# Optimization experiments

Hardware: AMD Instinct MI355X
Metric: run time of the kernel (lower is better)

## Reference

```python
import math
import jax, jax.numpy as jnp
from jax import lax

D_MODEL = 1024
BATCH = 32
SEQ = 2048
DEPTH = 2

GRID_W = 64
CTX_LEN = 256
MIX_W = D_MODEL
D_FF = 4 * D_MODEL
N_EVEN = (DEPTH + 1) // 2
N_ODD = DEPTH // 2
DEEPNORM_ALPHA = (2.0 * DEPTH) ** 0.25
DEEPNORM_BETA = (8.0 * DEPTH) ** -0.25
LN_EPS = 1e-5
N_MOD = 6

HY_W = MIX_W // 2
HY_SHORT = 3
HY_BANDS = 16
HY_PE_DIM = 2 * HY_BANDS + 1
HY_FFN = 64
HY_DECAY_MIN = -math.log(1e-2) / 1.5
HY_DECAY_MAX = -math.log(1e-2) / 0.3

HEAD_DIM = 64
SWA_HEADS = (MIX_W - HY_W) // HEAD_DIM
SWA_KV_HEADS = 2
SWA_GROUP = SWA_HEADS // SWA_KV_HEADS
WINDOW = 128
SWA_BLOCK = 128
ROPE_BASE = 10000.0

E_HY_COLS = 3 * HY_W
E_Q_COLS = SWA_HEADS * HEAD_DIM
E_KV_COLS = SWA_KV_HEADS * HEAD_DIM
E_IN_COLS = E_HY_COLS + E_Q_COLS + 2 * E_KV_COLS

RW_HEAD = 64
RW_W = MIX_W // 2
RW_HEADS = RW_W // RW_HEAD
RW_DECAY_LORA = 64
RW_AAA_LORA = 64
RW_GATE_LORA = 128
RW_GN_EPS = 64e-5
RW_COLS = 3 * RW_W + 2 * RW_DECAY_LORA + 2 * RW_AAA_LORA + RW_GATE_LORA

DN_HEAD = 128
DN_W = MIX_W - RW_W
DN_HEADS = DN_W // DN_HEAD
DN_SHORT = 3
DN_CHUNK = 64
DN_COLS = 4 * DN_W + 4 * DN_HEADS
O_IN_COLS = RW_COLS + DN_COLS


F32 = jnp.float32


def layer_norm(x, g, b):
    xf = x.astype(F32)
    mu = jnp.mean(xf, -1, keepdims=True)
    var = jnp.mean(jnp.square(xf - mu), -1, keepdims=True)
    return ((xf - mu) * lax.rsqrt(var + LN_EPS) * g + b).astype(x.dtype)


def l2_normalize(t, eps=1e-6):
    tf = t.astype(F32)
    return tf * lax.rsqrt(jnp.sum(tf * tf, -1, keepdims=True) + eps)


def centred_conv(u, w):
    width = w.shape[0]
    pad = width // 2
    L = u.shape[1]
    up = jnp.pad(u, ((0, 0), (pad, pad), (0, 0)))
    out = up[:, 0:L] * w[0]
    for j in range(1, width):
        out = out + up[:, j:j + L] * w[j]
    return out


def sq_relu_mlp(h, w1, w2):
    return jnp.square(jax.nn.relu(h @ w1)) @ w2


def hyena_filters(L, w1, b1, w2, b2, freq, w3, decay):
    t = jnp.arange(L, dtype=F32)
    t_norm = t / max(L - 1, 1)
    bands = jnp.linspace(1e-4, HY_BANDS - 1, HY_BANDS, dtype=F32)
    ang = 2.0 * math.pi * t[:, None] * bands[None, :] / L
    pe = jnp.concatenate([t_norm[:, None], jnp.cos(ang), -jnp.sin(ang)], axis=-1)
    h = jnp.sin(freq * (pe @ w1 + b1))
    h = jnp.sin(freq * (h @ w2 + b2))
    h = (h @ w3) * jnp.exp(-t_norm[:, None] * jnp.abs(decay))
    return h[:, :HY_W], h[:, HY_W:]


def bidir_long_conv(u, h_fwd, h_bwd, bias):
    L = u.shape[1]
    k = jnp.concatenate([h_fwd, jnp.zeros_like(h_fwd[:1]), h_bwd[:0:-1]], axis=0)
    uf = jnp.fft.rfft(u.astype(F32), n=2 * L, axis=1)
    kf = jnp.fft.rfft(k.astype(F32), n=2 * L, axis=0)
    y = jnp.fft.irfft(uf * kf[None], n=2 * L, axis=1)[:, :L]
    return (y + u.astype(F32) * bias).astype(u.dtype)


def hyena_mixer(p, conv_w, w1, b1, w2, b2, freq, w3, decay, bias):
    z = centred_conv(p, conv_w)
    x0, x1, v = jnp.split(z, 3, axis=-1)
    h_f, h_b = hyena_filters(p.shape[1], w1, b1, w2, b2, freq, w3, decay)
    return x0 * bidir_long_conv(x1 * v, h_f, h_b, bias)


def axial_rope(t):
    L = t.shape[1]
    pos = jnp.arange(L, dtype=jnp.int32)
    half = HEAD_DIM // 2
    quarter = half // 2
    inv_freq = ROPE_BASE ** (-jnp.arange(quarter, dtype=F32) / quarter)
    tf = t.astype(F32)

    def rot(u, p):
        ang = p.astype(F32)[:, None] * inv_freq[None, :]
        cos = jnp.cos(ang)[None, :, None, :]
        sin = jnp.sin(ang)[None, :, None, :]
        u1, u2 = u[..., :quarter], u[..., quarter:]
        return jnp.concatenate([u1 * cos - u2 * sin, u1 * sin + u2 * cos], axis=-1)

    out = jnp.concatenate([rot(tf[..., :half], pos // GRID_W), rot(tf[..., half:], pos % GRID_W)], axis=-1)
    return out.astype(t.dtype)


def sink_softmax(s, sink):
    sk = sink.astype(F32)[None, :, :, None, None]
    m = jnp.maximum(jnp.max(s, -1, keepdims=True), sk)
    p = jnp.exp(s - m)
    return p / (jnp.sum(p, -1, keepdims=True) + jnp.exp(sk - m))


def windowed_attention_latent(q, k, v, kc, vc, sink):
    bsz, L = q.shape[0], q.shape[1]
    n_blk = L // SWA_BLOCK
    span = SWA_BLOCK + 2 * WINDOW
    scale = HEAD_DIM ** -0.5
    kp = jnp.pad(k, ((0, 0), (WINDOW, WINDOW), (0, 0), (0, 0)))
    vp = jnp.pad(v, ((0, 0), (WINDOW, WINDOW), (0, 0), (0, 0)))

    def one_block(b):
        start = b * SWA_BLOCK
        qb = lax.dynamic_slice_in_dim(q, start, SWA_BLOCK, axis=1)
        kb = lax.dynamic_slice_in_dim(kp, start, span, axis=1)
        vb = lax.dynamic_slice_in_dim(vp, start, span, axis=1)
        qpos = start + jnp.arange(SWA_BLOCK)
        kpos = start - WINDOW + jnp.arange(span)
        ok = (jnp.abs(qpos[:, None] - kpos[None, :]) <= WINDOW) & (kpos[None, :] >= 0) & (kpos[None, :] < L)
        s_loc = jnp.einsum('bqhgd,bkhd->bhgqk', qb, kb).astype(F32) * scale
        s_loc = jnp.where(ok, s_loc, -jnp.inf)
        s_ctx = jnp.einsum('bqhgd,bchd->bhgqc', qb, kc).astype(F32) * scale
        p = sink_softmax(jnp.concatenate([s_loc, s_ctx], axis=-1), sink).astype(v.dtype)
        return (jnp.einsum('bhgqk,bkhd->bqhgd', p[..., :span], vb)
                + jnp.einsum('bhgqc,bchd->bqhgd', p[..., span:], vc))

    o = lax.map(one_block, jnp.arange(n_blk))
    return jnp.moveaxis(o, 0, 1).reshape(bsz, L, SWA_HEADS * HEAD_DIM)


def context_attention(qc, kc, vc, sink):
    bsz, Lc = qc.shape[0], qc.shape[1]
    s = jnp.einsum('bqhgd,bchd->bhgqc', qc, kc).astype(F32) * (HEAD_DIM ** -0.5)
    p = sink_softmax(s, sink).astype(vc.dtype)
    return jnp.einsum('bhgqc,bchd->bqhgd', p, vc).reshape(bsz, Lc, SWA_HEADS * HEAD_DIM)


def split_swa(p):
    bsz, L = p.shape[0], p.shape[1]
    o1 = E_HY_COLS
    o2 = o1 + E_Q_COLS
    o3 = o2 + E_KV_COLS
    q = p[..., o1:o2].reshape(bsz, L, SWA_HEADS, HEAD_DIM)
    k = p[..., o2:o3].reshape(bsz, L, SWA_KV_HEADS, HEAD_DIM)
    v = p[..., o3:].reshape(bsz, L, SWA_KV_HEADS, HEAD_DIM)
    return q, k, v


def even_mixer(h_lat, h_ctx, w_in, w_out, hy_conv, hy_w1, hy_b1, hy_w2, hy_b2, hy_freq, hy_w3,
               hy_decay, hy_bias, sink, ctx_out):
    bsz, L = h_lat.shape[0], h_lat.shape[1]
    Lc = h_ctx.shape[1]
    p_lat = h_lat @ w_in
    p_ctx = h_ctx @ w_in
    sink_g = sink.reshape(SWA_KV_HEADS, SWA_GROUP)
    q, k, v = split_swa(p_lat)
    qc, kc, vc = split_swa(p_ctx)
    q = axial_rope(q).reshape(bsz, L, SWA_KV_HEADS, SWA_GROUP, HEAD_DIM)
    k = axial_rope(k)
    y_a = hyena_mixer(p_lat[..., :E_HY_COLS], hy_conv, hy_w1, hy_b1, hy_w2, hy_b2, hy_freq, hy_w3,
                      hy_decay, hy_bias)
    y_b = windowed_attention_latent(q, k, v, kc, vc, sink_g)
    y_lat = jnp.concatenate([y_a, y_b], axis=-1) @ w_out
    if not ctx_out:
        return y_lat, None
    yc_a = hyena_mixer(p_ctx[..., :E_HY_COLS], hy_conv, hy_w1, hy_b1, hy_w2, hy_b2, hy_freq, hy_w3,
                       hy_decay, hy_bias)
    yc_b = context_attention(qc.reshape(bsz, Lc, SWA_KV_HEADS, SWA_GROUP, HEAD_DIM), kc, vc, sink_g)
    y_ctx = jnp.concatenate([yc_a, yc_b], axis=-1) @ w_out
    return y_lat, y_ctx


def _heads(t):
    return t.astype(F32).reshape(t.shape[0], t.shape[1], RW_HEADS, RW_HEAD)


def rwkv7_features(p, mu, w0, w2, a0, a2, g2, k_k, k_a):
    bsz, L = p.shape[0], p.shape[1]
    pp = jnp.pad(p, ((0, 0), (1, 1), (0, 0)))
    p = p + mu * (0.5 * (pp[:, :-2] + pp[:, 2:]) - p)
    o1, o2, o3 = RW_W, 2 * RW_W, 3 * RW_W
    o4 = o3 + 2 * RW_DECAY_LORA
    o5 = o4 + 2 * RW_AAA_LORA
    r, k, v = p[..., :o1], p[..., o1:o2], p[..., o2:o3]
    wd = p[..., o3:o4].reshape(bsz, L, 2, RW_DECAY_LORA)
    ad = p[..., o4:o5].reshape(bsz, L, 2, RW_AAA_LORA)
    gd = p[..., o5:]
    w_log = -jax.nn.softplus(-(w0 + jnp.einsum('bldr,drc->bldc', jnp.tanh(wd), w2))) - 0.5
    decay = jnp.exp(-jnp.exp(w_log.astype(F32)))
    a = jax.nn.sigmoid(a0 + jnp.einsum('bldr,drc->bldc', ad, a2))
    g = jax.nn.sigmoid(gd) @ g2
    kk = l2_normalize((k * k_k).reshape(bsz, L, RW_HEADS, RW_HEAD)).reshape(bsz, L, RW_W)
    k_dir = k[:, :, None] * (1.0 + (a - 1.0) * k_a)
    b_dir = kk[:, :, None] * a
    return r, v, g, kk, decay, k_dir, b_dir


def rwkv7_scan(r, decay, k, v, kk, b, s0, reverse):
    def step(S, inp):
        r_t, w_t, k_t, v_t, kk_t, b_t = inp
        sa = jnp.einsum('bhvk,bhk->bhv', S, kk_t)
        S = S * w_t[:, :, None, :] - sa[..., None] * b_t[:, :, None, :] + v_t[..., None] * k_t[:, :, None, :]
        return S, jnp.einsum('bhvk,bhk->bhv', S, r_t)

    xs = tuple(jnp.moveaxis(t, 1, 0) for t in (r, decay, k, v, kk, b))
    S, ys = lax.scan(step, s0, xs, reverse=reverse)
    return jnp.moveaxis(ys, 0, 1), S
# ... rest of the reference not shown
```

## Files before the change

### kernel.hip

```cpp
#include <hip/hip_runtime.h>
#include <hip/hip_cooperative_groups.h>
#include <cstdio>
#include <cstdint>
namespace cg = cooperative_groups;

typedef unsigned short u16;
typedef __attribute__((ext_vector_type(8))) short bf16x8;
typedef __attribute__((ext_vector_type(4))) float f32x4;
typedef __attribute__((ext_vector_type(16))) float f32x16;

#define DEV __device__ __forceinline__

constexpr int NLAT = 65536, NCTX = 8192, NTOK = 73728;
constexpr int PS0 = 2304;
constexpr int PS1 = 4096;
constexpr int DNO = 1920;
constexpr float ALPHA = 1.4142135623730951f;

constexpr size_t OFF_WIN0 = 0;
constexpr size_t OFF_WOUT0 = OFF_WIN0 + (size_t)2304 * 1024 * 2;
constexpr size_t OFF_W1_0 = OFF_WOUT0 + (size_t)1024 * 1024 * 2;
constexpr size_t OFF_W1_1 = OFF_W1_0 + (size_t)4096 * 1024 * 2;
constexpr size_t OFF_W2_0 = OFF_W1_1 + (size_t)4096 * 1024 * 2;
constexpr size_t OFF_W2_1 = OFF_W2_0 + (size_t)4096 * 1024 * 2;
constexpr size_t OFF_WIN1 = OFF_W2_1 + (size_t)4096 * 1024 * 2;
constexpr size_t OFF_WOUT1 = OFF_WIN1 + (size_t)4096 * 1024 * 2;
constexpr size_t OFF_MODV = OFF_WOUT1 + (size_t)1024 * 1024 * 2;
constexpr size_t OFF_KR2048 = OFF_MODV + (size_t)2 * 33 * 6144 * 4;
constexpr size_t OFF_KR256 = OFF_KR2048 + (size_t)512 * 4096 * 2;
constexpr size_t OFF_ROPE = OFF_KR256 + (size_t)512 * 512 * 2;
constexpr size_t OFF_BSUM = OFF_ROPE + 8192;
constexpr size_t OFF_G2T = OFF_BSUM + (size_t)65536 * 16 * 4;
constexpr size_t OFF_BAR = OFF_G2T + (size_t)512 * 128 * 2;
constexpr size_t OFF_X = (size_t)64 << 20;
constexpr size_t OFF_HY = OFF_X + (size_t)NTOK * 1024 * 2;
constexpr size_t OFF_BIG = OFF_HY + (size_t)NTOK * 1024 * 2;
constexpr size_t WS_NEED = OFF_BIG + (size_t)NTOK * 4096 * 2;
static_assert(OFF_BAR + 16384 <= OFF_X, "ws map");
constexpr size_t SO_U = 0;
constexpr size_t SO_X0 = SO_U + (size_t)512 * 32 * 2048 * 2;
constexpr size_t SO_UC = SO_X0 + (size_t)512 * 32 * 2048 * 2;
constexpr size_t SO_X0C = SO_UC + (size_t)512 * 32 * 256 * 2;

struct Params {
  const float *x, *c, *ctx, *c_ctx, *mod_w, *mod_b, *ln_g, *ln_b, *mlp_w1, *mlp_w2, *e_w_in, *e_w_out, *hy_conv,
      *hy_w1, *hy_b1, *hy_w2, *hy_b2, *hy_freq, *hy_w3, *hy_decay, *hy_bias, *attn_sink, *o_w_in, *o_w_out,
      *rw_mu, *rw_w0, *rw_w2, *rw_a0, *rw_a2, *rw_g2, *rw_kk, *rw_ka, *rw_rk, *rw_lnx_g, *rw_lnx_b,
      *dn_conv, *dn_A_log, *dn_dt_bias, *dn_norm_g;
  float* out;
  char* ws;
};

DEV u16 f2bf(float f) { unsigned u = __float_as_uint(f); u += 0x7fffu + ((u >> 16) & 1u); return (u16)(u >> 16); }
DEV float bf2f(u16 h) { return __uint_as_float(((unsigned)h) << 16); }
DEV float bflo(unsigned u) { return __uint_as_float(u << 16); }
DEV float bfhi(unsigned u) { return __uint_as_float(u & 0xffff0000u); }
DEV unsigned pack2(float a, float b) { return (unsigned)f2bf(a) | ((unsigned)f2bf(b) << 16); }
DEV void unpack8(const uint4& v, float* f) {
  f[0] = bflo(v.x); f[1] = bfhi(v.x); f[2] = bflo(v.y); f[3] = bfhi(v.y);
  f[4] = bflo(v.z); f[5] = bfhi(v.z); f[6] = bflo(v.w); f[7] = bfhi(v.w);
}
DEV uint4 pack8(const float* f) {
  uint4 v; v.x = pack2(f[0], f[1]); v.y = pack2(f[2], f[3]); v.z = pack2(f[4], f[5]); v.w = pack2(f[6], f[7]); return v;
}
DEV int modrow(int r) { return r < NLAT ? (r >> 11) : 32; }
DEV float sigm(float x) { return 1.f / (1.f + __expf(-x)); }
DEV float silu(float x) { return x / (1.f + __expf(-x)); }
DEV float softplus(float x) { return fmaxf(x, 0.f) + __logf(1.f + __expf(-fabsf(x))); }
DEV float fast_tanh(float x) { return 1.f - 2.f / (1.f + __expf(2.f * x)); }
DEV float wave_sum(float v) {
#pragma unroll
  for (int o = 32; o > 0; o >>= 1) v += __shfl_xor(v, o, 64);
  return v;
}

extern __shared__ __attribute__((aligned(16))) char dyn_smem[];
#define LAS __attribute__((address_space(3)))
constexpr int HALF_LDS = 65536;
constexpr int HS_OFF = 2 * HALF_LDS;
constexpr int LDS_BYTES = HS_OFF + 256;
#define VTID ((int)(threadIdx.x & 255))
#define VHALF ((int)__builtin_amdgcn_readfirstlane((int)(threadIdx.x >> 8)))
#define VBID ((int)(blockIdx.x * 2 + VHALF))
#define VNB ((int)(gridDim.x * 2))
DEV void hsync() {
  LAS unsigned* cnt = (LAS unsigned*)(dyn_smem + HS_OFF) + VHALF * 16;
  asm volatile("s_waitcnt vmcnt(0) lgkmcnt(0)" ::: "memory");
  unsigned tgt = 0u;
  if ((threadIdx.x & 63) == 0) {
    const unsigned old = __hip_atomic_fetch_add(cnt, 1u, __ATOMIC_RELAXED, __HIP_MEMORY_SCOPE_WORKGROUP);
    tgt = (old & ~3u) + 4u;
  }
  tgt = __builtin_amdgcn_readfirstlane(tgt);
  while (__hip_atomic_load(cnt, __ATOMIC_RELAXED, __HIP_MEMORY_SCOPE_WORKGROUP) < tgt) __builtin_amdgcn_s_sleep(0);
  asm volatile("s_waitcnt lgkmcnt(0)" ::: "memory");
}
#define HSYNC() hsync()

DEV void transpose_tile(const float* __restrict__ src, int K, int N, int Npad, u16* __restrict__ dst, int tile,
                               u16* sm) {
  const int tid = VTID;
  const int ntn = Npad >> 6;
  const int tk = tile / ntn, tn = tile - tk * ntn;
  const int n = tid & 63, kq = tid >> 6;
  const int gn = tn * 64 + n;
#pragma unroll 4
  for (int i = 0; i < 16; ++i) {
    int k = kq + 4 * i;
    float v = (gn < N) ? src[(size_t)(tk * 64 + k) * N + gn] : 0.f;
    sm[n * 66 + k] = f2bf(v);
  }
  HSYNC();
  const int n2 = tid >> 2, q = tid & 3;
  const unsigned* s32 = (const unsigned*)sm + (n2 * 66 + q * 16) / 2;
  uint4 a, b;
  a.x = s32[0]; a.y = s32[1]; a.z = s32[2]; a.w = s32[3];
  b.x = s32[4]; b.y = s32[5]; b.z = s32[6]; b.w = s32[7];
  u16* d = dst + (size_t)(tn * 64 + n2) * K + tk * 64 + q * 16;
  *(uint4*)d = a;
  *(uint4*)(d + 8) = b;
  HSYNC();
}

DEV void modv_item(const Params& p, int it, float* sl) {
  const int tid = VTID;
  const int l = it / 288, rem = it % 288, cc = rem / 3, rg = rem % 3;
  for (int idx = tid; idx < 11 * 1024; idx += 256) {
    int r = rg * 11 + (idx >> 10), k = idx & 1023;
    float cv = (r < 32) ? p.c[r * 1024 + k] : p.c_ctx[k];
    sl[idx] = cv / (1.f + expf(-cv));
  }
  HSYNC();
  const int cl = tid & 63, kg = tid >> 6;
  const int col = cc * 64 + cl;
  float acc[11];
#pragma unroll
  for (int r = 0; r < 11; ++r) acc[r] = 0.f;
  const float* w = p.mod_w + (size_t)l * 1024 * 6144 + (size_t)(kg * 256) * 6144 + col;
#pragma unroll 8
  for (int k = 0; k < 256; ++k) {
    float wv = w[(size_t)k * 6144];
#pragma unroll
    for (int r = 0; r < 11; ++r) acc[r] += sl[r * 1024 + kg * 256 + k] * wv;
  }
  HSYNC();
  float* red = sl;
#pragma unroll
  for (int r = 0; r < 11; ++r) red[(kg * 11 + r) * 64 + cl] = acc[r];
  HSYNC();
  for (int idx = tid; idx < 11 * 64; idx += 256) {
    int r = idx >> 6, c2 = idx & 63;
    float v = red[(0 * 11 + r) * 64 + c2] + red[(1 * 11 + r) * 64 + c2] + red[(2 * 11 + r) * 64 + c2] + red[(3 * 11 + r) * 64 + c2];
    int gcol = cc * 64 + c2;
    ((float*)(p.ws + OFF_MODV))[(size_t)(l * 33 + rg * 11 + r) * 6144 + gcol] = v + p.mod_b[l * 6144 + gcol];
  }
  HSYNC();
}

DEV void filter_item(const Params& p, int it, float* sm) {
  const int L = it < 2048 ? 2048 : 256;
  const int t = it < 2048 ? it : it - 2048;
  u16* R = (u16*)(p.ws + (L == 2048 ? OFF_KR2048 : OFF_KR256));
  float* pe = sm; float* h1 = sm + 64; float* h2 = sm + 128;
  const int tid = VTID;
  const float tn = (float)t / (float)(L - 1);
  if (tid < 33) {
    float v;
    if (tid == 0) v = tn;
    else {
      int i = (tid - 1) & 15;
      double band = 1e-4 + (double)i * ((15.0 - 1e-4) / 15.0);
      double ang = 2.0 * 3.14159265358979323846 * (double)t * band / (double)L;
      v = (tid <= 16) ? (float)cos(ang) : (float)(-sin(ang));
    }
    pe[tid] = v;
  }
  HSYNC();
  if (tid < 64) {
    float acc = p.hy_b1[tid];
#pragma unroll 11
    for (int i = 0; i < 33; ++i) acc += pe[i] * p.hy_w1[i * 64 + tid];
    h1[tid] = sinf(p.hy_freq[tid] * acc);
  }
  HSYNC();
  if (tid < 64) {
    float acc = p.hy_b2[tid];
#pragma unroll 16
    for (int i = 0; i < 64; ++i) acc += h1[i] * p.hy_w2[i * 64 + tid];
    h2[tid] = sinf(p.hy_freq[tid] * acc);
  }
  HSYNC();
#pragma unroll 1
  for (int q = 0; q < 4; ++q) {
    int o = tid + 256 * q;
    float acc = 0.f;
#pragma unroll 16
    for (int i = 0; i < 64; ++i) acc += h2[i] * p.hy_w3[i * 1024 + o];
    float val = acc * expf(-tn * fabsf(p.hy_decay[o]));
    if (o < 512) {
      if (t == 0) val += p.hy_bias[o];
      R[(size_t)o * 2 * L + L - t] = f2bf(val);
    } else {
      int c = o - 512;
      if (t >= 1) R[(size_t)c * 2 * L + L + t] = f2bf(val);
      else R[(size_t)c * 2 * L] = 0;
    }
  }
  HSYNC();
}

DEV void phase_prep(const Params& p, char* smem) {
  constexpr int T_IN0 = 16 * 36, T_OUT = 16 * 16, T_W = 16 * 64;
  constexpr int E0 = T_IN0, E1 = E0 + T_OUT, E2 = E1 + T_W, E3 = E2 + T_W, E4 = E3 + T_W, E5 = E4 + T_W,
                E6 = E5 + T_W, E7 = E6 + T_OUT, E8 = E7 + 576, E9 = E8 + 2304, E10 = E9 + 1, E11 = E10 + 16;
  for (int it = VBID; it < E11; it += VNB) {
    if (it >= E10) transpose_tile(p.rw_g2, 128, 512, 512, (u16*)(p.ws + OFF_G2T), it - E10, (u16*)smem);
    else if (it < E0) transpose_tile(p.e_w_in, 1024, 2304, 2304, (u16*)(p.ws + OFF_WIN0), it, (u16*)smem);
    else if (it < E1) transpose_tile(p.e_w_out, 1024, 1024, 1024, (u16*)(p.ws + OFF_WOUT0), it - E0, (u16*)smem);
    else if (it < E2) transpose_tile(p.mlp_w1, 1024, 4096, 4096, (u16*)(p.ws + OFF_W1_0), it - E1, (u16*)smem);
    else if (it < E3) transpose_tile(p.mlp_w1 + (size_t)1024 * 4096, 1024, 4096, 4096, (u16*)(p.ws + OFF_W1_1), it - E2, (u16*)smem);
    else if (it < E4) transpose_tile(p.mlp_w2, 4096, 1024, 1024, (u16*)(p.ws + OFF_W2_0), it - E3, (u16*)smem);
    else if (it < E5) transpose_tile(p.mlp_w2 + (size_t)1024 * 4096, 4096, 1024, 1024, (u16*)(p.ws + OFF_W2_1), it - E4, (u16*)smem);
    else if (it < E6) transpose_tile(p.o_w_in, 1024, 3984, 4096, (u16*)(p.ws + OFF_WIN1), it - E5, (u16*)smem);
    else if (it < E7) transpose_tile(p.o_w_out, 1024, 1024, 1024, (u16*)(p.ws + OFF_WOUT1), it - E6, (u16*)smem);
    else if (it < E8) modv_item(p, it - E7, (float*)smem);
    else if (it < E9) filter_item(p, it - E8, (float*)smem);
    else {
      float2* tab = (float2*)(p.ws + OFF_ROPE);
      for (int q = 0; q < 4; ++q) {
        int e = VTID * 4 + q;
        int pos = e >> 4, i = e & 15;
        float inv = powf(10000.f, -(float)i / 16.f);
        float ang = (float)pos * inv;
        tab[e] = make_float2(cosf(ang), sinf(ang));
      }
    }
  }
}

DEV void phase_init(const Params& p) {
  const float* mv = (const float*)(p.ws + OFF_MODV);
  u16* X = (u16*)(p.ws + OFF_X);
  u16* HM = (u16*)(p.ws + OFF_HY);
  const size_t total = (size_t)NTOK * 128;
  for (size_t i = (size_t)VBID * 256 + VTID; i < total; i += (size_t)VNB * 256) {
    int r = (int)(i >> 7), c8 = (int)(i & 127) * 8;
    const float* src = r < NLAT ? p.x + (size_t)r * 1024 + c8 : p.ctx + (size_t)(r - NLAT) * 1024 + c8;
    float4 v0 = *(const float4*)src, v1 = *(const float4*)(src + 4);
    const float* m = mv + (size_t)modrow(r) * 6144 + c8;
    float4 h0 = *(const float4*)m, h1 = *(const float4*)(m + 4);
    float4 s0 = *(const float4*)(m + 1024), s1 = *(const float4*)(m + 1028);
    float f[8] = {v0.x, v0.y, v0.z, v0.w, v1.x, v1.y, v1.z, v1.w};
    float sh[8] = {h0.x, h0.y, h0.z, h0.w, h1.x, h1.y, h1.z, h1.w};
    float sc[8] = {s0.x, s0.y, s0.z, s0.w, s1.x, s1.y, s1.z, s1.w};
    float g[8];
#pragma unroll
    for (int j = 0; j < 8; ++j) g[j] = f[j] * (1.f + sc[j]) + sh[j];
    *(uint4*)(X + (size_t)r * 1024 + c8) = pack8(f);
    *(uint4*)(HM + (size_t)r * 1024 + c8) = pack8(g);
  }
}

template <int EPI>
DEV void gemm_phase(const u16* __restrict__ A, int lda, const u16* __restrict__ Bt, int K, int M, int N,
                    u16* __restrict__ C, int ldc, const float* __restrict__ gate, char* smem) {
  const int tid = threadIdx.x, lane = tid & 63, wave = tid >> 6;
  const int wm = wave >> 2, wn = wave & 3;
  const int fr = lane & 15, fq = lane >> 4;
  const int tn = N >> 8, tm = M >> 8, tiles = tm * tn;
  const int nk = K >> 6;
  const int drow = wave * 8 + (lane >> 3);
  const int dchunk = (lane & 7) ^ ((drow >> 1) & 7);
  const size_t lda64 = (size_t)lda * 64, ldb64 = (size_t)K * 64;
  const int sw = fr >> 1;
  const bool xcd_order = (gridDim.x & 7) == 0 && (tm & 31) == 0;
  const int mx = tm >> 3;
  for (int it = blockIdx.x; it < tiles; it += gridDim.x) {
    int tm_i, tn_i;
    if (xcd_order) {
      const int x = it & 7, local = it >> 3;
      const int mg = local / (4 * tn), r = local - mg * 4 * tn;
      tn_i = r >> 2;
      tm_i = x * mx + mg * 4 + (r & 3);
    } else { tm_i = it / tn; tn_i = it - tm_i * tn; }
    const int m0 = tm_i << 8, n0 = tn_i << 8;
    const u16* ag = A + (size_t)(m0 + drow) * lda + dchunk * 8;
    const u16* bg = Bt + (size_t)(n0 + drow) * K + dchunk * 8;
    f32x4 acc[8][4];
#pragma unroll
    for (int i = 0; i < 8; ++i)
#pragma unroll
      for (int j = 0; j < 4; ++j) acc[i][j] = (f32x4){0.f, 0.f, 0.f, 0.f};
#define G_ISSUE(KT, ST)                                                                                  \
  {                                                                                                      \
    const u16* a2 = ag + (KT)*64;                                                                        \
    const u16* b2 = bg + (KT)*64;                                                                        \
    char* la = smem + (ST)*65536 + wave * 1024;                                                          \
    _Pragma("unroll") for (int j = 0; j < 4; ++j) {                                                      \
      __builtin_amdgcn_global_load_lds((const unsigned*)(a2 + j * lda64), (unsigned*)(la + j * 8192), 16, 0, 0);          \
      __builtin_amdgcn_global_load_lds((const unsigned*)(b2 + j * ldb64), (unsigned*)(la + 32768 + j * 8192), 16, 0, 0);  \
    }                                                                                                    \
  }
    G_ISSUE(0, 0)
    for (int kt = 0; kt < nk; ++kt) {
      asm volatile("s_waitcnt vmcnt(0)" ::: "memory");
      __syncthreads();
      if (kt + 1 < nk) G_ISSUE(kt + 1, (kt + 1) & 1)
      const u16* As = (const u16*)(smem + (kt & 1) * 65536);
      const u16* Bs = As + 16384;
#define LDA(i, ks) (*(const bf16x8*)(As + (wm * 128 + (i) * 16 + fr) * 64 + ((((ks) * 4 + fq) ^ sw) * 8)))
#define LDB(j, ks) (*(const bf16x8*)(Bs + (wn * 64 + (j) * 16 + fr) * 64 + ((((ks) * 4 + fq) ^ sw) * 8)))
#define SB __builtin_amdgcn_sched_barrier(0)
#define MFMA_H(R, X0, Y0) acc[R][0] = __builtin_amdgcn_mfma_f32_16x16x32_bf16(X0, Y0, acc[R][0], 0, 0, 0);
#define MFMA_T(R, X0, X1, Y0, Y1, Y2, Y3)                                                  \
  acc[R][1] = __builtin_amdgcn_mfma_f32_16x16x32_bf16(X0, Y1, acc[R][1], 0, 0, 0);         \
  acc[R][2] = __builtin_amdgcn_mfma_f32_16x16x32_bf16(X0, Y2, acc[R][2], 0, 0, 0);         \
  acc[R][3] = __builtin_amdgcn_mfma_f32_16x16x32_bf16(X0, Y3, acc[R][3], 0, 0, 0);         \
  acc[R + 1][0] = __builtin_amdgcn_mfma_f32_16x16x32_bf16(X1, Y0, acc[R + 1][0], 0, 0, 0); \
  acc[R + 1][1] = __builtin_amdgcn_mfma_f32_16x16x32_bf16(X1, Y1, acc[R + 1][1], 0, 0, 0); \
  acc[R + 1][2] = __builtin_amdgcn_mfma_f32_16x16x32_bf16(X1, Y2, acc[R + 1][2], 0, 0, 0); \
  acc[R + 1][3] = __builtin_amdgcn_mfma_f32_16x16x32_bf16(X1, Y3, acc[R + 1][3], 0, 0, 0);
      {
        bf16x8 b0 = LDB(0, 0), b1 = LDB(1, 0), b2 = LDB(2, 0), b3 = LDB(3, 0);
        bf16x8 a0 = LDA(0, 0), a1 = LDA(1, 0);
        bf16x8 n0, n1, c0, c1, c2, c3;
        SB; MFMA_H(0, a0, b0) SB; n0 = LDA(2, 0); n1 = LDA(3, 0); SB; MFMA_T(0, a0, a1, b0, b1, b2, b3) SB;
        MFMA_H(2, n0, b0) SB; a0 = LDA(4, 0); a1 = LDA(5, 0); SB; MFMA_T(2, n0, n1, b0, b1, b2, b3) SB;
        MFMA_H(4, a0, b0) SB; n0 = LDA(6, 0); n1 = LDA(7, 0); SB; MFMA_T(4, a0, a1, b0, b1, b2, b3) SB;
        MFMA_H(6, n0, b0) SB;
        c0 = LDB(0, 1); c1 = LDB(1, 1); c2 = LDB(2, 1); c3 = LDB(3, 1); a0 = LDA(0, 1); a1 = LDA(1, 1);
        SB; MFMA_T(6, n0, n1, b0, b1, b2, b3) SB;
        MFMA_H(0, a0, c0) SB; n0 = LDA(2, 1); n1 = LDA(3, 1); SB; MFMA_T(0, a0, a1, c0, c1, c2, c3) SB;
        MFMA_H(2, n0, c0) SB; a0 = LDA(4, 1); a1 = LDA(5, 1); SB; MFMA_T(2, n0, n1, c0, c1, c2, c3) SB;
        MFMA_H(4, a0, c0) SB; n0 = LDA(6, 1); n1 = LDA(7, 1); SB; MFMA_T(4, a0, a1, c0, c1, c2, c3) SB;
        MFMA_H(6, n0, c0) MFMA_T(6, n0, n1, c0, c1, c2, c3) SB;
      }
#undef LDA
#undef LDB
#undef SB
#undef MFMA_H
#undef MFMA_T
    }
#undef G_ISSUE
    u16* Cs = (u16*)smem;
#pragma unroll 1
    for (int hp = 0; hp < 2; ++hp) {
      __syncthreads();
      if (wm == hp) {
#pragma unroll
        for (int i = 0; i < 8; ++i)
#pragma unroll
          for (int j = 0; j < 4; ++j)
#pragma unroll
            for (int e = 0; e < 4; ++e) {
              float v = acc[i][j][e];
              if (EPI == 1) { v = fmaxf(v, 0.f); v = v * v; }
              Cs[(i * 16 + fq * 4 + e) * 264 + wn * 64 + j * 16 + fr] = f2bf(v);
            }
      }
      __syncthreads();
#pragma unroll 2
      for (int q = 0; q < 8; ++q) {
        const int chunk = tid + q * 512;
        const int row = chunk >> 5, cc = chunk & 31;
        uint4 cv = *(const uint4*)(Cs + row * 264 + cc * 8);
        const int grow = m0 + hp * 128 + row;
        u16* dst = C + (size_t)grow * ldc + n0 + cc * 8;
        if (EPI == 2) {
          float a[8], xo[8], y[8];
          unpack8(cv, a);
          unpack8(*(const uint4*)dst, xo);
          const float* gr = gate + (size_t)modrow(grow) * 6144 + n0 + cc * 8;
          float4 g0 = *(const float4*)gr, g1 = *(const float4*)(gr + 4);
          float gg[8] = {g0.x, g0.y, g0.z, g0.w, g1.x, g1.y, g1.z, g1.w};
#pragma unroll
          for (int j = 0; j < 8; ++j) y[j] = ALPHA * xo[j] + gg[j] * a[j];
          cv = pack8(y);
        }
        *(uint4*)dst = cv;
      }
    }
    __syncthreads();
  }
}

template <bool FINAL>
DEV void ln_phase(const Params& p, int M, const float* __restrict__ g, const float* __restrict__ b,
                         const float* __restrict__ modl  , int shi, int sci) {
  u16* X = (u16*)(p.ws + OFF_X);
  u16* HM = (u16*)(p.ws + OFF_HY);
  const int lane = VTID & 63;
  const int gw = VBID * 4 + (VTID >> 6), nw = VNB * 4;
  uint4 nx0 = make_uint4(0u, 0u, 0u, 0u), nx1 = nx0;
  if (gw < M) {
    nx0 = *(const uint4*)(X + (size_t)gw * 1024 + lane * 8);
    nx1 = *(const uint4*)(X + (size_t)gw * 1024 + 512 + lane * 8);
  }
  for (int row = gw; row < M; row += nw) {
    u16* xr = X + (size_t)row * 1024;
    float f[16];
    unpack8(nx0, f);
    unpack8(nx1, f + 8);
    if (row + nw < M) {
      nx0 = *(const uint4*)(xr + (size_t)nw * 1024 + lane * 8);
      nx1 = *(const uint4*)(xr + (size_t)nw * 1024 + 512 + lane * 8);
    }
    float s = 0.f, q = 0.f;
#pragma unroll
    for (int j = 0; j < 16; ++j) { s += f[j]; q += f[j] * f[j]; }
#pragma unroll
    for (int o = 32; o > 0; o >>= 1) { s += __shfl_xor(s, o, 64); q += __shfl_xor(q, o, 64); }
    const float mu = s * (1.f / 1024.f);
    const float rs = rsqrtf(fmaxf(q * (1.f / 1024.f) - mu * mu, 0.f) + 1e-5f);
#pragma unroll
    for (int j = 0; j < 16; ++j) f[j] -= mu;
#pragma unroll
    for (int hh = 0; hh < 2; ++hh) {
      const int c0 = hh * 512 + lane * 8;
      float y[8];
#pragma unroll
      for (int j = 0; j < 8; ++j) y[j] = f[hh * 8 + j] * rs * g[c0 + j] + b[c0 + j];
      if (FINAL) {
        float* o = p.out + (size_t)row * 1024 + c0;
        *(float4*)o = make_float4(y[0], y[1], y[2], y[3]);
        *(float4*)(o + 4) = make_float4(y[4], y[5], y[6], y[7]);
      } else {
        *(uint4*)(xr + c0) = pack8(y);
        const float* m = modl + (size_t)modrow(row) * 6144;
        float h[8];
#pragma unroll
        for (int j = 0; j < 8; ++j) h[j] = y[j] * (1.f + m[sci * 1024 + c0 + j]) + m[shi * 1024 + c0 + j];
        *(uint4*)(HM + (size_t)row * 1024 + c0) = pack8(h);
      }
    }
  }
}

DEV void hyprep_item(const Params& p, int it, char* smem) {
  u16* su = (u16*)smem;
  u16* sx = su + 64 * 66;
  const u16* P = (const u16*)(p.ws + OFF_BIG);
  const int tid = VTID;
  const int ct = it & 7, st = it >> 3;
  int b, t0, L, rowbase;
  u16 *U, *X0;
  if (st < 1024) { b = st >> 5; t0 = (st & 31) * 64; L = 2048; rowbase = b * 2048;
    U = (u16*)((char*)p.out + SO_U); X0 = (u16*)((char*)p.out + SO_X0); }
  else { int s2 = st - 1024; b = s2 >> 2; t0 = (s2 & 3) * 64; L = 256; rowbase = NLAT + b * 256;
    U = (u16*)((char*)p.out + SO_UC); X0 = (u16*)((char*)p.out + SO_X0C); }
  const int c0 = ct * 64;
  {
    const int t = tid >> 2, cq = tid & 3;
    float z[3][16];
#pragma unroll
    for (int g = 0; g < 3; ++g)
#pragma unroll
      for (int j = 0; j < 16; ++j) z[g][j] = 0.f;
#pragma unroll
    for (int tap = 0; tap < 3; ++tap) {
      const int tt = t0 + t + tap - 1;
      if (tt >= 0 && tt < L) {
#pragma unroll
        for (int g = 0; g < 3; ++g) {
          const int col = g * 512 + c0 + cq * 16;
          const u16* src = P + (size_t)(rowbase + tt) * PS0 + col;
          float f[16];
          unpack8(*(const uint4*)src, f);
          unpack8(*(const uint4*)(src + 8), f + 8);
          const float* w = p.hy_conv + tap * 1536 + col;
#pragma unroll
          for (int j = 0; j < 16; ++j) z[g][j] += f[j] * w[j];
        }
      }
    }
#pragma unroll
    for (int j = 0; j < 16; ++j) {
      su[t * 66 + cq * 16 + j] = f2bf(z[1][j] * z[2][j]);
      sx[t * 66 + cq * 16 + j] = f2bf(z[0][j]);
    }
  }
  HSYNC();
  {
    const int c = tid >> 2, tq = tid & 3;
    unsigned wu[8], wx[8];
#pragma unroll
    for (int j = 0; j < 8; ++j) {
      wu[j] = (unsigned)su[(tq * 16 + 2 * j) * 66 + c] | ((unsigned)su[(tq * 16 + 2 * j + 1) * 66 + c] << 16);
      wx[j] = (unsigned)sx[(tq * 16 + 2 * j) * 66 + c] | ((unsigned)sx[(tq * 16 + 2 * j + 1) * 66 + c] << 16);
    }
    const size_t o = ((size_t)(c0 + c) * 32 + b) * L + t0 + tq * 16;
    *(uint4*)(U + o) = make_uint4(wu[0], wu[1], wu[2], wu[3]);
    *(uint4*)(U + o + 8) = make_uint4(wu[4], wu[5], wu[6], wu[7]);
    *(uint4*)(X0 + o) = make_uint4(wx[0], wx[1], wx[2], wx[3]);
    *(uint4*)(X0 + o + 8) = make_uint4(wx[4], wx[5], wx[6], wx[7]);
  }
  HSYNC();
}

DEV void rope_item(const Params& p, int it) {
  u16* P = (u16*)(p.ws + OFF_BIG);
  const float2* tab = (const float2*)(p.ws + OFF_ROPE);
  const int task = it * 256 + VTID;
  const int row = task / 40, rem = task - row * 40;
  const int head = rem >> 2, pr = rem & 3;
  const int d0 = (pr >> 1) * 32 + (pr & 1) * 8;
  const int t = row & 2047;
  const int posc = (pr >> 1) ? (t & 63) : (t >> 6);
  const int fi0 = (pr & 1) * 8;
  u16* ptr = P + (size_t)row * PS0 + 1536 + head * 64 + d0;
  float u1[8], u2[8], o1[8], o2[8];
  unpack8(*(const uint4*)ptr, u1);
  unpack8(*(const uint4*)(ptr + 16), u2);
#pragma unroll
  for (int j = 0; j < 8; ++j) {
    float2 cs = tab[posc * 16 + fi0 + j];
    o1[j] = u1[j] * cs.x - u2[j] * cs.y;
    o2[j] = u1[j] * cs.y + u2[j] * cs.x;
  }
  *(uint4*)ptr = pack8(o1);
  *(uint4*)(ptr + 16) = pack8(o2);
}

DEV void phase_hyprep_rope(const Params& p, char* smem) {
  constexpr int NH = 9216, NR = 10240;
  for (int it = VBID; it < NH + NR; it += VNB) {
    if (it < NH) hyprep_item(p, it, smem);
    else rope_item(p, it - NH);
  }
}

template <int L, int NT>
DEV void conv_item(const Params& p, int c, int th, char* smem) {
  const u16* R = (const u16*)(p.ws + (L == 2048 ? OFF_KR2048 : OFF_KR256)) + (size_t)c * 2 * L;
  const u16* U = (const u16*)((const char*)p.out + (L == 2048 ? SO_U : SO_UC));
  const u16* X0 = (const u16*)((const char*)p.out + (L == 2048 ? SO_X0 : SO_X0C));
  u16* Y = (u16*)(p.ws + OFF_HY);
  u16* Rs0 = (u16*)smem;
  u16* Rs1 = Rs0 + 2 * L + 8;
  const int tid = VTID, lane = tid & 63, wave = tid >> 6;
  for (int i = tid; i < 2 * L; i += 256) {
    Rs0[i] = R[i];
    Rs1[i] = (i + 1 < 2 * L) ? R[i + 1] : (u16)0;
  }
  HSYNC();
  const int r = lane & 31, h = lane >> 5;
  const char* lanebase = (r & 1) ? (const char*)Rs1 + 2 * (8 * h - r + L - 1) : (const char*)Rs0 + 2 * (8 * h - r + L);
  const u16* Ub = U + ((size_t)c * 32 + r) * L + 8 * h;
  const int tw0 = th * 1024 + wave * NT * 32;
  f32x16 acc[NT];
#pragma unroll
  for (int i = 0; i < NT; ++i)
#pragma unroll
    for (int e = 0; e < 16; ++e) acc[i][e] = 0.f;
  uint4 nb = *(const uint4*)Ub;
  for (int st = 0; st < L / 16; ++st) {
    uint4 cur = nb;
    if (st + 1 < L / 16) nb = *(const uint4*)(Ub + (st + 1) * 16);
    bf16x8 bfrag = *(bf16x8*)&cur;
#pragma unroll
    for (int i = 0; i < NT; ++i) {
      const unsigned* ap = (const unsigned*)(lanebase + 2 * (st * 16 - (tw0 + i * 32)));
      uint4 av = make_uint4(ap[0], ap[1], ap[2], ap[3]);
      acc[i] = __builtin_amdgcn_mfma_f32_32x32x16_bf16(*(bf16x8*)&av, bfrag, acc[i], 0, 0, 0);
    }
  }
  const int rowbase = (L == 2048) ? r * 2048 : NLAT + r * 256;
#pragma unroll
  for (int i = 0; i < NT; ++i) {
#pragma unroll
    for (int g4 = 0; g4 < 4; ++g4) {
      const int tt = tw0 + i * 32 + 8 * g4 + 4 * h;
      uint2 xv = *(const uint2*)(X0 + ((size_t)c * 32 + r) * L + tt);
      float x0[4] = {bflo(xv.x), bfhi(xv.x), bflo(xv.y), bfhi(xv.y)};
#pragma unroll
      for (int e = 0; e < 4; ++e) Y[(size_t)(rowbase + tt + e) * 1024 + c] = f2bf(acc[i][g4 * 4 + e] * x0[e]);
    }
  }
  HSYNC();
}

DEV void attn_item(const Params& p, int b, int hq, int qb, bool isctx, char* smem) {
  const u16* P = (const u16*)(p.ws + OFF_BIG);
  u16* Y = (u16*)(p.ws + OFF_HY);
  u16* Ks = (u16*)smem;
  u16* Vt = Ks + 64 * 72;
  const int tid = VTID, lane = tid & 63, wave = tid >> 6;
  const int nq = lane & 15, quad = lane >> 4;
  const int qrow = (isctx ? NLAT + b * 256 : b * 2048) + qb * 64 + wave * 16 + nq;
  const int qpos = qb * 64 + wave * 16 + nq;
  const int hkv = hq >> 2;
  const int kcol = 2048 + hkv * 64, vcol = 2176 + hkv * 64;
  bf16x8 qf[2];
#pragma unroll
  for (int ks = 0; ks < 2; ++ks)
    qf[ks] = *(const bf16x8*)(P + (size_t)qrow * PS0 + 1536 + hq * 64 + ks * 32 + quad * 8);
  float m = p.attn_sink[hq];
  float lsum = (quad == 0) ? 1.f : 0.f;
  f32x4 oacc[4];
#pragma unroll
  for (int n = 0; n < 4; ++n) oacc[n] = (f32x4){0.f, 0.f, 0.f, 0.f};
  const int nloc = isctx ? 0 : 5;
  for (int ti = 0; ti < nloc + 4; ++ti) {
    int krow0, k0 = 0;
    bool masked;
    if (ti < nloc) {
      k0 = qb * 64 - 128 + ti * 64;
      if (k0 < 0 || k0 >= 2048) continue;
      krow0 = b * 2048 + k0; masked = true;
    } else { krow0 = NLAT + b * 256 + (ti - nloc) * 64; masked = false; }
    HSYNC();
    {
      const int key = tid >> 2, part = tid & 3;
      const u16* kp = P + (size_t)(krow0 + key) * PS0 + kcol + part * 16;
      const u16* vp = P + (size_t)(krow0 + key) * PS0 + vcol + part * 16;
      uint4 k0v = *(const uint4*)kp, k1v = *(const uint4*)(kp + 8);
      uint4 v0v = *(const uint4*)vp, v1v = *(const uint4*)(vp + 8);
      *(uint4*)(Ks + key * 72 + part * 16) = k0v;
      *(uint4*)(Ks + key * 72 + part * 16 + 8) = k1v;
      unsigned vw[8] = {v0v.x, v0v.y, v0v.z, v0v.w, v1v.x, v1v.y, v1v.z, v1v.w};
#pragma unroll
      for (int j = 0; j < 8; ++j) {
        Vt[(part * 16 + 2 * j) * 72 + key] = (u16)(vw[j] & 0xffffu);
        Vt[(part * 16 + 2 * j + 1) * 72 + key] = (u16)(vw[j] >> 16);
      }
    }
    HSYNC();
    f32x4 s[4];
#pragma unroll
    for (int n = 0; n < 4; ++n) {
      s[n] = (f32x4){0.f, 0.f, 0.f, 0.f};
#pragma unroll
      for (int ks = 0; ks < 2; ++ks) {
        bf16x8 kf = *(const bf16x8*)(Ks + (n * 16 + nq) * 72 + ks * 32 + quad * 8);
        s[n] = __builtin_amdgcn_mfma_f32_16x16x32_bf16(kf, qf[ks], s[n], 0, 0, 0);
      }
    }
    float mx = -1e30f;
#pragma unroll
    for (int n = 0; n < 4; ++n)
#pragma unroll
      for (int e = 0; e < 4; ++e) {
        float v = s[n][e] * 0.125f;
        if (masked) {
          int kpos = k0 + n * 16 + quad * 4 + e;
          int d = qpos - kpos;
          if (d > 128 || d < -128) v = -1e30f;
        }
        s[n][e] = v;
        mx = fmaxf(mx, v);
      }
    mx = fmaxf(mx, __shfl_xor(mx, 16, 64));
    mx = fmaxf(mx, __shfl_xor(mx, 32, 64));
    const float mn = fmaxf(m, mx);
    const float al = __expf(m - mn);
    m = mn;
    float ps = 0.f;
#pragma unroll
    for (int n = 0; n < 4; ++n)
#pragma unroll
      for (int e = 0; e < 4; ++e) { float pv = __expf(s[n][e] - mn); s[n][e] = pv; ps += pv; }
    lsum = lsum * al + ps;
#pragma unroll
    for (int n = 0; n < 4; ++n)
#pragma unroll
      for (int e = 0; e < 4; ++e) oacc[n][e] *= al;
#pragma unroll
    for (int hh = 0; hh < 2; ++hh) {
      uint4 pw;
      pw.x = pack2(s[2 * hh][0], s[2 * hh][1]); pw.y = pack2(s[2 * hh][2], s[2 * hh][3]);
      pw.z = pack2(s[2 * hh + 1][0], s[2 * hh + 1][1]); pw.w = pack2(s[2 * hh + 1][2], s[2 * hh + 1][3]);
      bf16x8 pb = *(bf16x8*)&pw;
#pragma unroll
      for (int n = 0; n < 4; ++n) {
        const u16* vr = Vt + (n * 16 + nq) * 72 + quad * 4;
        uint2 va = *(const uint2*)(vr + (2 * hh) * 16);
        uint2 vb = *(const uint2*)(vr + (2 * hh + 1) * 16);
        uint4 vv = make_uint4(va.x, va.y, vb.x, vb.y);
        oacc[n] = __builtin_amdgcn_mfma_f32_16x16x32_bf16(*(bf16x8*)&vv, pb, oacc[n], 0, 0, 0);
      }
    }
  }
  lsum += __shfl_xor(lsum, 16, 64);
  lsum += __shfl_xor(lsum, 32, 64);
  const float inv = 1.f / lsum;
  u16* yo = Y + (size_t)qrow * 1024 + 512 + hq * 64 + quad * 4;
#pragma unroll
// ... 864 lines not shown
```

Measured before the change: 8.112 ms.

## Prefetch next GEMM tile's first K-slice during the epilogue of current tile

The persistent GEMM loop now computes the next tile's coordinates and issues the async global-to-LDS load of its first K-slice into stage 0 before running the current tile's epilogue. The epilogue staging buffer moves to the stage-1 half of LDS, which overflows slightly, so the hsync counter offset is pushed back by 2 KB. The epilogue's __syncthreads are replaced with raw s_barrier plus lgkmcnt waits so the pending vector-memory loads are not drained at each barrier. This hides part of the per-tile prologue load latency, at the cost of more LDS and more delicate synchronisation.

Measured after the change: 8.021 ms. Within noise of the previous version (-1.1%).

```diff
diff --git a/kernel.hip b/kernel.hip
--- a/kernel.hip
+++ b/kernel.hip
@@ -77,7 +77,7 @@
 extern __shared__ __attribute__((aligned(16))) char dyn_smem[];
 #define LAS __attribute__((address_space(3)))
 constexpr int HALF_LDS = 65536;
-constexpr int HS_OFF = 2 * HALF_LDS;
+constexpr int HS_OFF = 2 * HALF_LDS + 2048;
 constexpr int LDS_BYTES = HS_OFF + 256;
 #define VTID ((int)(threadIdx.x & 255))
 #define VHALF ((int)__builtin_amdgcn_readfirstlane((int)(threadIdx.x >> 8)))
@@ -275,17 +275,27 @@
   const int sw = fr >> 1;
   const bool xcd_order = (gridDim.x & 7) == 0 && (tm & 31) == 0;
   const int mx = tm >> 3;
+#define G_COORDS(IT, M0, N0)                                                   \
+  {                                                                            \
+    int tm_i, tn_i;                                                            \
+    if (xcd_order) {                                                           \
+      const int x = (IT) & 7, local = (IT) >> 3;                               \
+      const int mg = local / (4 * tn), r = local - mg * 4 * tn;                \
+      tn_i = r >> 2;                                                           \
+      tm_i = x * mx + mg * 4 + (r & 3);                                        \
+    } else { tm_i = (IT) / tn; tn_i = (IT) - tm_i * tn; }                      \
+    M0 = tm_i << 8; N0 = tn_i << 8;                                            \
+  }
+  int m0 = 0, n0 = 0;
+  const u16* ag = A;
+  const u16* bg = Bt;
+  bool primed = false;
   for (int it = blockIdx.x; it < tiles; it += gridDim.x) {
-    int tm_i, tn_i;
-    if (xcd_order) {
-      const int x = it & 7, local = it >> 3;
-      const int mg = local / (4 * tn), r = local - mg * 4 * tn;
-      tn_i = r >> 2;
-      tm_i = x * mx + mg * 4 + (r & 3);
-    } else { tm_i = it / tn; tn_i = it - tm_i * tn; }
-    const int m0 = tm_i << 8, n0 = tn_i << 8;
-    const u16* ag = A + (size_t)(m0 + drow) * lda + dchunk * 8;
-    const u16* bg = Bt + (size_t)(n0 + drow) * K + dchunk * 8;
+    if (!primed) {
+      G_COORDS(it, m0, n0)
+      ag = A + (size_t)(m0 + drow) * lda + dchunk * 8;
+      bg = Bt + (size_t)(n0 + drow) * K + dchunk * 8;
+    }
     f32x4 acc[8][4];
 #pragma unroll
     for (int i = 0; i < 8; ++i)
@@ -301,7 +311,7 @@
       __builtin_amdgcn_global_load_lds((const unsigned*)(b2 + j * ldb64), (unsigned*)(la + 32768 + j * 8192), 16, 0, 0);  \
     }                                                                                                    \
   }
-    G_ISSUE(0, 0)
+    if (!primed) G_ISSUE(0, 0)
     for (int kt = 0; kt < nk; ++kt) {
       asm volatile("s_waitcnt vmcnt(0)" ::: "memory");
       __syncthreads();
@@ -341,11 +351,21 @@
 #undef MFMA_H
 #undef MFMA_T
     }
-#undef G_ISSUE
-    u16* Cs = (u16*)smem;
+    const int cm0 = m0, cn0 = n0;
+    primed = false;
+    if (it + (int)gridDim.x < tiles) {
+      G_COORDS(it + (int)gridDim.x, m0, n0)
+      ag = A + (size_t)(m0 + drow) * lda + dchunk * 8;
+      bg = Bt + (size_t)(n0 + drow) * K + dchunk * 8;
+      G_ISSUE(0, 0)
+      primed = true;
+    }
+    u16* Cs = (u16*)(smem + 65536);
 #pragma unroll 1
     for (int hp = 0; hp < 2; ++hp) {
-      __syncthreads();
+      asm volatile("s_waitcnt lgkmcnt(0)" ::: "memory");
+      __builtin_amdgcn_s_barrier();
+      asm volatile("" ::: "memory");
       if (wm == hp) {
 #pragma unroll
         for (int i = 0; i < 8; ++i)
@@ -358,19 +378,21 @@
               Cs[(i * 16 + fq * 4 + e) * 264 + wn * 64 + j * 16 + fr] = f2bf(v);
             }
       }
-      __syncthreads();
+      asm volatile("s_waitcnt lgkmcnt(0)" ::: "memory");
+      __builtin_amdgcn_s_barrier();
+      asm volatile("" ::: "memory");
 #pragma unroll 2
       for (int q = 0; q < 8; ++q) {
         const int chunk = tid + q * 512;
         const int row = chunk >> 5, cc = chunk & 31;
         uint4 cv = *(const uint4*)(Cs + row * 264 + cc * 8);
-        const int grow = m0 + hp * 128 + row;
-        u16* dst = C + (size_t)grow * ldc + n0 + cc * 8;
+        const int grow = cm0 + hp * 128 + row;
+        u16* dst = C + (size_t)grow * ldc + cn0 + cc * 8;
         if (EPI == 2) {
           float a[8], xo[8], y[8];
           unpack8(cv, a);
           unpack8(*(const uint4*)dst, xo);
-          const float* gr = gate + (size_t)modrow(grow) * 6144 + n0 + cc * 8;
+          const float* gr = gate + (size_t)modrow(grow) * 6144 + cn0 + cc * 8;
           float4 g0 = *(const float4*)gr, g1 = *(const float4*)(gr + 4);
           float gg[8] = {g0.x, g0.y, g0.z, g0.w, g1.x, g1.y, g1.z, g1.w};
 #pragma unroll
@@ -380,8 +402,12 @@
         *(uint4*)dst = cv;
       }
     }
-    __syncthreads();
-  }
+    asm volatile("s_waitcnt lgkmcnt(0)" ::: "memory");
+    __builtin_amdgcn_s_barrier();
+    asm volatile("" ::: "memory");
+  }
+#undef G_ISSUE
+#undef G_COORDS
 }
 
 template <bool FINAL>
```
